# Kernel tuning notes

Hardware: AMD Instinct MI355X
Metric: run time of the kernel (lower is better)

## Reference

```python
import math
import jax, jax.numpy as jnp
from jax import lax

D_MODEL = 1024
BATCH = 8
SEQ = 4096
DEPTH = 2

CTX_LEN = 256
GRID_W = 64
Q_BLOCK = 128
ROPE_BASE = 10000.0
EPS = 1e-6

GQA_HEADS = 8
GQA_KV_HEADS = 2
GQA_HEAD_DIM = 64
MLA_HEADS = 8
MLA_Q_RANK = 256
MLA_KV_RANK = 128
MLA_NOPE_DIM = 64
MLA_ROPE_DIM = 32
MLA_V_DIM = 64
ATTN_WIDTH = GQA_HEADS * GQA_HEAD_DIM + MLA_HEADS * MLA_V_DIM
ATTN_SPLITS = (GQA_HEADS * GQA_HEAD_DIM, GQA_KV_HEADS * GQA_HEAD_DIM, GQA_KV_HEADS * GQA_HEAD_DIM,
               MLA_Q_RANK, MLA_KV_RANK, MLA_ROPE_DIM, ATTN_WIDTH)
ATTN_IN = (GQA_HEADS + 2 * GQA_KV_HEADS) * GQA_HEAD_DIM + MLA_Q_RANK + MLA_KV_RANK + MLA_ROPE_DIM + ATTN_WIDTH
HY_WIDTH = D_MODEL
HY_ORDER = 2
HY_SHORT = 3
HY_BANDS = 16
HY_EMB = 1 + 2 * HY_BANDS
HY_FFN = 64
HY_FAST_DECAY = 0.3
HY_SLOW_DECAY = 1.5
HY_DECAY_TARGET = 1e-2


def _f32(a):
    return a.astype(jnp.float32)


def split_cols(p, sizes):
    out, start = [], 0
    for n in sizes:
        out.append(p[..., start:start + n])
        start += n
    return out


def rms_norm(x, w):
    xf = _f32(x)
    y = xf * lax.rsqrt(jnp.mean(xf * xf, axis=-1, keepdims=True) + EPS)
    return (y * _f32(w)).astype(x.dtype)


def modulate(x, norm_w, shift, scale):
    return rms_norm(x, norm_w) * (1 + scale) + shift


def axial_rope_tables(n_tokens, rot_dim):
    n_rows = n_tokens // GRID_W
    rows = jnp.repeat(jnp.arange(n_rows, dtype=jnp.int32), GRID_W)
    cols = jnp.tile(jnp.arange(GRID_W, dtype=jnp.int32), n_rows)
    quarter = rot_dim // 4
    inv_freq = ROPE_BASE ** (-jnp.arange(quarter, dtype=jnp.float32) / quarter)
    ang_r = _f32(rows)[:, None] * inv_freq
    ang_c = _f32(cols)[:, None] * inv_freq
    return (jnp.cos(ang_r), jnp.sin(ang_r), jnp.cos(ang_c), jnp.sin(ang_c))


def rotate_pairs(x, cos, sin):
    a, b = jnp.split(x, 2, axis=-1)
    return jnp.concatenate([a * cos - b * sin, b * cos + a * sin], axis=-1)


def apply_axial_rope(x, tables):
    cr, sr, cc, sc = (t[:, None, :].astype(x.dtype) for t in tables)
    xr, xc = jnp.split(x, 2, axis=-1)
    return jnp.concatenate([rotate_pairs(xr, cr, sr), rotate_pairs(xc, cc, sc)], axis=-1)


def block_attention(q, k, v, scale):
    B, Lq, Hkv, G, d = q.shape
    nb = Lq // Q_BLOCK
    kf, vf = _f32(k), _f32(v)
    qb = jnp.moveaxis(q.reshape(B, nb, Q_BLOCK, Hkv, G, d), 1, 0)

    def one_block(qi):
        s = jnp.einsum("bqhgd,bkhd->bhgqk", _f32(qi), kf) * scale
        p = jax.nn.softmax(s, axis=-1)
        return jnp.einsum("bhgqk,bkhe->bqhge", p, vf)

    o = lax.map(one_block, qb)
    return jnp.moveaxis(o, 0, 1).reshape(B, Lq, Hkv * G, v.shape[-1]).astype(v.dtype)


def attn_project(h, w_in, q_norm_w, k_norm_w, cq_norm_w, ckv_norm_w, w_uq, w_ukv, rope_a, rope_m):
    B, L, _ = h.shape
    q_a, k_a, v_a, c_q, c_kv, k_pe, gate = split_cols(h @ w_in, ATTN_SPLITS)
    q_a = rms_norm(q_a.reshape(B, L, GQA_HEADS, GQA_HEAD_DIM), q_norm_w)
    k_a = rms_norm(k_a.reshape(B, L, GQA_KV_HEADS, GQA_HEAD_DIM), k_norm_w)
    v_a = v_a.reshape(B, L, GQA_KV_HEADS, GQA_HEAD_DIM)
    q_m = (rms_norm(c_q, cq_norm_w) @ w_uq).reshape(B, L, MLA_HEADS, MLA_NOPE_DIM + MLA_ROPE_DIM)
    kv_m = (rms_norm(c_kv, ckv_norm_w) @ w_ukv).reshape(B, L, MLA_HEADS, MLA_NOPE_DIM + MLA_V_DIM)
    q_nope, q_pe = q_m[..., :MLA_NOPE_DIM], q_m[..., MLA_NOPE_DIM:]
    k_nope, v_m = kv_m[..., :MLA_NOPE_DIM], kv_m[..., MLA_NOPE_DIM:]
    k_pe = k_pe.reshape(B, L, 1, MLA_ROPE_DIM)
    if rope_a is not None:
        q_a = apply_axial_rope(q_a, rope_a)
        k_a = apply_axial_rope(k_a, rope_a)
        q_pe = apply_axial_rope(q_pe, rope_m)
        k_pe = apply_axial_rope(k_pe, rope_m)
    q_m = jnp.concatenate([q_nope, q_pe], axis=-1)
    k_m = jnp.concatenate([k_nope, jnp.broadcast_to(k_pe, (B, L, MLA_HEADS, MLA_ROPE_DIM))], axis=-1)
    return q_a, k_a, v_a, q_m, k_m, v_m, gate


def attn_mixer(h_lat, h_ctx, w_in, q_norm_w, k_norm_w, cq_norm_w, ckv_norm_w, w_uq, w_ukv, w_out, with_ctx_out):
    L = h_lat.shape[1]
    rope_a = axial_rope_tables(L, GQA_HEAD_DIM)
    rope_m = axial_rope_tables(L, MLA_ROPE_DIM)
    lq_a, lk_a, lv_a, lq_m, lk_m, lv_m, l_gate = attn_project(
        h_lat, w_in, q_norm_w, k_norm_w, cq_norm_w, ckv_norm_w, w_uq, w_ukv, rope_a, rope_m)
    cq_a, ck_a, cv_a, cq_m, ck_m, cv_m, c_gate = attn_project(
        h_ctx, w_in, q_norm_w, k_norm_w, cq_norm_w, ckv_norm_w, w_uq, w_ukv, None, None)

    def mix(q_a, q_m, gate, k_a, v_a, k_m, v_m):
        B, Lq = q_a.shape[:2]
        o_a = block_attention(q_a.reshape(B, Lq, GQA_KV_HEADS, GQA_HEADS // GQA_KV_HEADS, GQA_HEAD_DIM),
                              k_a, v_a, GQA_HEAD_DIM ** -0.5)
        o_m = block_attention(q_m[:, :, :, None, :], k_m, v_m, (MLA_NOPE_DIM + MLA_ROPE_DIM) ** -0.5)
        o = jnp.concatenate([o_a.reshape(B, Lq, -1), o_m.reshape(B, Lq, -1)], axis=-1)
        return (o * jax.nn.silu(gate)) @ w_out

    y_lat = mix(lq_a, lq_m, l_gate,
                jnp.concatenate([ck_a, lk_a], axis=1), jnp.concatenate([cv_a, lv_a], axis=1),
                jnp.concatenate([ck_m, lk_m], axis=1), jnp.concatenate([cv_m, lv_m], axis=1))
    y_ctx = mix(cq_a, cq_m, c_gate, ck_a, cv_a, ck_m, cv_m) if with_ctx_out else None
    return y_lat, y_ctx


def hyena_filters(L, w1, b1, w2, b2, w3, b3, freq):
    t = jnp.linspace(0.0, 1.0, L, dtype=jnp.float32)[:, None]
    w = (2.0 * math.pi / L) * jnp.arange(L, dtype=jnp.float32)[:, None]
    bands = jnp.linspace(1e-4, HY_BANDS - 1, HY_BANDS, dtype=jnp.float32)
    emb = jnp.concatenate([t, jnp.cos(w * bands), -jnp.sin(w * bands)], axis=-1)
    hid = jnp.sin(_f32(freq) * (emb @ _f32(w1) + _f32(b1)))
    hid = jnp.sin(_f32(freq) * (hid @ _f32(w2) + _f32(b2)))
    h = (hid @ _f32(w3) + _f32(b3)).reshape(L, HY_ORDER, 2, HY_WIDTH)
    max_decay = math.log(HY_DECAY_TARGET) / HY_FAST_DECAY
    min_decay = math.log(HY_DECAY_TARGET) / HY_SLOW_DECAY
    deltas = jnp.linspace(min_decay, max_decay, HY_WIDTH, dtype=jnp.float32)
    h = h * jnp.exp(-t * jnp.abs(deltas))[:, None, None, :]
    fwd, bwd = h[:, :, 0], h[:, :, 1]
    kern = jnp.concatenate([fwd, jnp.zeros((1, HY_ORDER, HY_WIDTH), jnp.float32), bwd[:0:-1]], axis=0)
    kern = kern / jnp.sum(jnp.abs(kern), axis=0, keepdims=True)
    return jnp.fft.rfft(kern, axis=0)


def long_conv(u, k_f, skip):
    L = u.shape[1]
    uf = _f32(u)
    y = jnp.fft.irfft(jnp.fft.rfft(uf, n=2 * L, axis=1) * k_f, n=2 * L, axis=1)[:, :L]
    return (y + uf * _f32(skip)).astype(u.dtype)


def short_conv(u, w, b):
    L = u.shape[1]
    pad = HY_SHORT // 2
    up = jnp.pad(u, ((0, 0), (pad, pad), (0, 0)))
    return sum(up[:, j:j + L] * w[j] for j in range(HY_SHORT)) + b


def hyena_mixer(h, w_in, conv_w, conv_b, f_w1, f_b1, f_w2, f_b2, f_w3, f_b3, freq, skip, w_out):
    L = h.shape[1]
    p = h @ w_in
    u = short_conv(p[..., :(HY_ORDER + 1) * HY_WIDTH], conv_w, conv_b)
    gate = p[..., (HY_ORDER + 1) * HY_WIDTH:]
    parts = jnp.split(u, HY_ORDER + 1, axis=-1)
    k_f = hyena_filters(L, f_w1, f_b1, f_w2, f_b2, f_w3, f_b3, freq)
    z = parts[0]
    for o in range(HY_ORDER):
        z = parts[o + 1] * long_conv(z, k_f[:, o], skip[o])
    return (z * jax.nn.silu(gate)) @ w_out


def setup_inputs(seed: int = 0) -> dict:
    key = jax.random.key(seed)
    ks = jax.random.split(key, 32)
    n_attn = (DEPTH + 1) // 2
    n_hy = DEPTH // 2
    f32 = jnp.float32

    def nrm(k, shape, fan_in):
        return jax.random.normal(k, shape, f32) * fan_in ** -0.5

    def gain(k, shape):
        return 1.0 + 0.05 * jax.random.normal(k, shape, f32)

    def small(k, shape, s=0.02):
        return s * jax.random.normal(k, shape, f32)

    return {
        "x": jax.random.normal(ks[0], (BATCH, SEQ, D_MODEL), f32),
        "c": jax.random.normal(ks[1], (BATCH, D_MODEL), f32),
        "ctx": jax.random.normal(ks[2], (BATCH, CTX_LEN, D_MODEL), f32),
        "c_ctx": jax.random.normal(ks[3], (D_MODEL,), f32),
        "ada_w": nrm(ks[4], (DEPTH, D_MODEL, 3 * D_MODEL), D_MODEL),
        "ada_b": small(ks[5], (DEPTH, 3 * D_MODEL)),
        "norm_w": gain(ks[6], (DEPTH, D_MODEL)),
        "attn_w_in": nrm(ks[7], (n_attn, D_MODEL, ATTN_IN), D_MODEL),
        "attn_q_norm": gain(ks[8], (n_attn, GQA_HEAD_DIM)),
        "attn_k_norm": gain(ks[9], (n_attn, GQA_HEAD_DIM)),
        "mla_q_norm": gain(ks[10], (n_attn, MLA_Q_RANK)),
        "mla_kv_norm": gain(ks[11], (n_attn, MLA_KV_RANK)),
        "mla_w_uq": nrm(ks[12], (n_attn, MLA_Q_RANK, MLA_HEADS * (MLA_NOPE_DIM + MLA_ROPE_DIM)), MLA_Q_RANK),
        "mla_w_ukv": nrm(ks[13], (n_attn, MLA_KV_RANK, MLA_HEADS * (MLA_NOPE_DIM + MLA_V_DIM)), MLA_KV_RANK),
        "attn_w_out": nrm(ks[14], (n_attn, ATTN_WIDTH, D_MODEL), ATTN_WIDTH),
        "hy_w_in": nrm(ks[15], (n_hy, D_MODEL, (HY_ORDER + 2) * HY_WIDTH), D_MODEL),
        "hy_conv_w": nrm(ks[16], (n_hy, HY_SHORT, (HY_ORDER + 1) * HY_WIDTH), HY_SHORT),
        "hy_conv_b": small(ks[17], (n_hy, (HY_ORDER + 1) * HY_WIDTH)),
        "hy_ffn_w1": nrm(ks[18], (n_hy, HY_EMB, HY_FFN), HY_EMB),
        "hy_ffn_b1": small(ks[19], (n_hy, HY_FFN), 0.1),
        "hy_ffn_w2": nrm(ks[20], (n_hy, HY_FFN, HY_FFN), HY_FFN),
        "hy_ffn_b2": small(ks[21], (n_hy, HY_FFN), 0.1),
        "hy_ffn_w3": nrm(ks[22], (n_hy, HY_FFN, HY_ORDER * 2 * HY_WIDTH), HY_FFN),
        "hy_ffn_b3": small(ks[23], (n_hy, HY_ORDER * 2 * HY_WIDTH), 0.1),
        "hy_freq": gain(ks[24], (n_hy, HY_FFN)),
        "hy_skip": small(ks[25], (n_hy, HY_ORDER, HY_WIDTH), 0.1),
        "hy_w_out": nrm(ks[26], (n_hy, HY_WIDTH, D_MODEL), HY_WIDTH),
        "final_norm_w": gain(ks[27], (D_MODEL,)),
    }


def reference(x, c, ctx, c_ctx, ada_w, ada_b, norm_w, attn_w_in, attn_q_norm, attn_k_norm,
              mla_q_norm, mla_kv_norm, mla_w_uq, mla_w_ukv, attn_w_out, hy_w_in, hy_conv_w, hy_conv_b,
              hy_ffn_w1, hy_ffn_b1, hy_ffn_w2, hy_ffn_b2, hy_ffn_w3, hy_ffn_b3, hy_freq, hy_skip,
              hy_w_out, final_norm_w):
    last_attn = (DEPTH - 1) - ((DEPTH - 1) % 2)
    s_lat = jax.nn.silu(c)
# ... rest of the reference not shown
```

## Files before the change

### kernel.hip

```cpp
#include <hip/hip_runtime.h>
#include <hip/hip_cooperative_groups.h>
#include <cstdio>
#include <cstdint>
namespace cg = cooperative_groups;

#ifndef MK_LAUNCHES
#define MK_LAUNCHES 1
#endif

#ifndef PROBE_REPEAT
#define PROBE_REPEAT -1
#endif
#ifndef DBG_SKIP
#define DBG_SKIP 0
#endif
#define DEV __device__ __forceinline__
typedef unsigned short bf16_t;
typedef short bf16x8 __attribute__((ext_vector_type(8)));
typedef short s16x4 __attribute__((ext_vector_type(4)));
typedef float f32x16 __attribute__((ext_vector_type(16)));
typedef float f32x4 __attribute__((ext_vector_type(4)));
typedef float f32x2 __attribute__((ext_vector_type(2)));
typedef unsigned u32x4 __attribute__((ext_vector_type(4)));
typedef unsigned u32x2 __attribute__((ext_vector_type(2)));
typedef __bf16 bf16x2_t __attribute__((ext_vector_type(2)));
#define LAS __attribute__((address_space(3)))

constexpr int NB = 8, SEQ = 4096, DM = 1024, CTXL = 256, LK = SEQ + CTXL;
constexpr int NTOK = NB * SEQ, NCTX = NB * CTXL, NALL = NTOK + NCTX;
constexpr int AIN = 2208, AINP = 2304;
constexpr float EPS = 1e-6f;
constexpr float LOG2E = 1.4426950408889634f;
constexpr float QSC_A = 0.125f * LOG2E;
constexpr float QSC_M = 0.10206207261596575f * LOG2E;

constexpr size_t MiB = 1ull << 20;
constexpr size_t WS_WIN = 0;
constexpr size_t WS_WUQ = 5 * MiB;
constexpr size_t WS_WUKV = 6 * MiB;
constexpr size_t WS_WOUT = 7 * MiB;
constexpr size_t WS_HWIN = 9 * MiB;
constexpr size_t WS_HWOUT = 17 * MiB;
constexpr size_t WS_W3 = 19 * MiB;
constexpr size_t WS_HID2 = 20 * MiB;
constexpr size_t WS_MOD0 = 21 * MiB;
constexpr size_t WS_MOD1 = WS_MOD0 + 9 * 3072 * 4;
constexpr size_t WS_SSUM = WS_MOD1 + 8 * 3072 * 4;
constexpr size_t WS_ROPE = WS_SSUM + 2048 * 4;
constexpr size_t WS_GR = 22 * MiB;
constexpr size_t WS_H0 = 64 * MiB;
constexpr size_t WS_PRAW = 136 * MiB;
constexpr size_t WS_QA = 297 * MiB;
constexpr size_t WS_KA = 329 * MiB;
constexpr size_t WS_VA = 338 * MiB;
constexpr size_t WS_CQN = 347 * MiB;
constexpr size_t WS_CKVN = 363 * MiB;
constexpr size_t WS_G = 372 * MiB;
constexpr size_t WS_QM = 64 * MiB;
constexpr size_t WS_KM = 136 * MiB;
constexpr size_t WS_VM = 190 * MiB;
constexpr size_t WS_OG = 226 * MiB;
constexpr size_t WS_H1 = 436 * MiB;
constexpr size_t WS_PT = 64 * MiB;
constexpr size_t WS_OG2 = 320 * MiB;
constexpr size_t WS_CTL = 500 * MiB;
constexpr size_t CTL_BYTES = 16384;
constexpr size_t WS_END = 500 * MiB + CTL_BYTES;
constexpr size_t WS2_KM = 436 * MiB;
constexpr size_t WS2_VM = 190 * MiB;
constexpr size_t WS2_OG = 226 * MiB;

constexpr int LDS_BYTES = 150 * 1024;

extern __shared__ __attribute__((aligned(16))) char lds_dyn[];
constexpr int LDS_WTAB = LDS_BYTES - 64 - 256;
__device__ __forceinline__ int lane_id() { int r; asm volatile("v_mbcnt_lo_u32_b32 %0, -1, 0\n\tv_mbcnt_hi_u32_b32 %0, -1, %0" : "=v"(r)); return r; }
__device__ __forceinline__ int hw_slot() { return (int)(__builtin_amdgcn_s_getreg((5 << 11) | 4) & 63u); }
__device__ __forceinline__ int wave_idx() { return __builtin_amdgcn_readfirstlane(*(volatile __attribute__((address_space(3))) int*)(__attribute__((address_space(3))) char*)(lds_dyn + LDS_WTAB + 4 * hw_slot())); }
#define TID() (wave_idx() * 64 + lane_id())

DEV float bf2f(bf16_t v) { return __uint_as_float(((unsigned)v) << 16); }
DEV unsigned pk2(float lo, float hi) { f32x2 v = {lo, hi}; bf16x2_t b = __builtin_convertvector(v, bf16x2_t); return __builtin_bit_cast(unsigned, b); }
DEV bf16_t f2bf(float f) { return (bf16_t)(pk2(f, 0.f) & 0xffffu); }
DEV float lo_bf(unsigned w) { return __uint_as_float(w << 16); }
DEV float hi_bf(unsigned w) { return __uint_as_float(w & 0xffff0000u); }
DEV int crow(int r, int hi) { return (r & 3) + 8 * (r >> 2) + 4 * hi; }
DEV float silu(float v) { return v * __builtin_amdgcn_rcpf(1.f + __expf(-v)); }
DEV void unpack8(const u32x4 w, float* v) { v[0] = lo_bf(w.x); v[1] = hi_bf(w.x); v[2] = lo_bf(w.y); v[3] = hi_bf(w.y); v[4] = lo_bf(w.z); v[5] = hi_bf(w.z); v[6] = lo_bf(w.w); v[7] = hi_bf(w.w); }
DEV u32x4 pack8(const float* v) { u32x4 w; w.x = pk2(v[0], v[1]); w.y = pk2(v[2], v[3]); w.z = pk2(v[4], v[5]); w.w = pk2(v[6], v[7]); return w; }

DEV float wave_sum(float v) {
#pragma unroll
    for (int o = 1; o < 64; o <<= 1) v += __shfl_xor(v, o);
    return v;
}
struct Params {
    const float *x, *c, *ctx, *c_ctx, *ada_w, *ada_b, *norm_w, *w_in, *q_norm, *k_norm, *cq_norm, *ckv_norm, *w_uq, *w_ukv, *w_out,
        *hy_w_in, *conv_w, *conv_b, *f_w1, *f_b1, *f_w2, *f_b2, *f_w3, *f_b3, *freq, *skip, *hy_w_out, *final_w;
    float* out; char* ws; int ph_lo, ph_hi;
};

constexpr int G_RS = 144;
constexpr int G_RB = 256 * G_RS, G_CB = 128 * G_RS, G_STAGE = G_RB + G_CB;
constexpr int T_RS = 576;

template <bool TR, class Epi>
DEV void gemm_tile(char* lds, const bf16_t* __restrict__ R, size_t ldr, const bf16_t* __restrict__ C, size_t ldc, int K, const Epi& epi, int ti0, int tj0) {
    const int tid = TID(), lane = tid & 63, wid = tid >> 6;
    const int wi = wid >> 1, wj = wid & 1, l31 = lane & 31, hi = lane >> 5;
    f32x16 acc[2][2];
#pragma unroll
    for (int a = 0; a < 2; ++a)
#pragma unroll
        for (int b = 0; b < 2; ++b)
#pragma unroll
            for (int r = 0; r < 16; ++r) acc[a][b][r] = 0.f;
    u32x4 rrX[4], rcX[2], rrY[4], rcY[2];
    const bf16_t* Rp; const bf16_t* Cp; int rl_off, cl_off;
    if (TR) { const int c = tid & 31, kr = tid >> 5; Rp = R + (size_t)kr * ldr + c * 8; rl_off = kr * T_RS + c * 16; }
    else { const int lr = tid >> 3, lc = tid & 7; Rp = R + (size_t)lr * ldr + lc * 8; rl_off = lr * G_RS + lc * 16; }
    { const int lr = tid >> 3, lc = tid & 7; Cp = C + (size_t)lr * ldc + lc * 8; cl_off = lr * G_RS + lc * 16; }
    const int nk = K / 64;
    int ra_off[2], cb_off[2];
#pragma unroll
    for (int t = 0; t < 2; ++t) {
        if (TR) { const int g1 = (lane >> 4) & 1, q = (lane & 15) >> 2, p = lane & 3; ra_off[t] = (8 * hi + q) * T_RS + (wi * 64 + t * 32 + 16 * g1 + 4 * p) * 2; }
        else ra_off[t] = (wi * 64 + t * 32 + l31) * G_RS + hi * 16;
        cb_off[t] = G_RB + (wj * 64 + t * 32 + l31) * G_RS + hi * 16;
    }
#define G_LOAD(kt, S) do { const int kk_ = (kt) < nk ? (kt) : nk - 1; \
        if (TR) { _Pragma("unroll") for (int p = 0; p < 4; ++p) rr##S[p] = *(const u32x4*)(Rp + ((size_t)kk_ * 64 + 16 * p) * ldr); } \
        else { _Pragma("unroll") for (int p = 0; p < 4; ++p) rr##S[p] = *(const u32x4*)(Rp + (size_t)(64 * p) * ldr + kk_ * 64); } \
        _Pragma("unroll") for (int p = 0; p < 2; ++p) rc##S[p] = *(const u32x4*)(Cp + (size_t)(64 * p) * ldc + kk_ * 64); } while (0)
#define G_STORE(buf, S) do { char* b_ = lds + (buf) * G_STAGE; \
        if (TR) { _Pragma("unroll") for (int p = 0; p < 4; ++p) *(u32x4*)(b_ + rl_off + 16 * p * T_RS) = rr##S[p]; } \
        else { _Pragma("unroll") for (int p = 0; p < 4; ++p) *(u32x4*)(b_ + rl_off + 64 * p * G_RS) = rr##S[p]; } \
        _Pragma("unroll") for (int p = 0; p < 2; ++p) *(u32x4*)(b_ + G_RB + cl_off + 64 * p * G_RS) = rc##S[p]; } while (0)
#define G_COMPUTE(buf) do { const char* b_ = lds + (buf) * G_STAGE; \
        _Pragma("unroll") for (int ks = 0; ks < 4; ++ks) { bf16x8 fa[2], fb[2]; \
            _Pragma("unroll") for (int t = 0; t < 2; ++t) { \
                if (TR) { \
                    const s16x4 lo = __builtin_bit_cast(s16x4, __builtin_amdgcn_ds_read_tr16_b64_v4i16((LAS s16x4*)(b_ + ra_off[t] + ks * 16 * T_RS))); \
                    const s16x4 hh = __builtin_bit_cast(s16x4, __builtin_amdgcn_ds_read_tr16_b64_v4i16((LAS s16x4*)(b_ + ra_off[t] + (ks * 16 + 4) * T_RS))); \
                    fa[t] = (bf16x8){lo[0], lo[1], lo[2], lo[3], hh[0], hh[1], hh[2], hh[3]}; \
                } else fa[t] = *(const bf16x8*)(b_ + ra_off[t] + ks * 32); \
                fb[t] = *(const bf16x8*)(b_ + cb_off[t] + ks * 32); } \
            _Pragma("unroll") for (int a = 0; a < 2; ++a) _Pragma("unroll") for (int b = 0; b < 2; ++b) acc[a][b] = __builtin_amdgcn_mfma_f32_32x32x16_bf16(fa[a], fb[b], acc[a][b], 0, 0, 0); } } while (0)
    G_LOAD(0, X); G_LOAD(1, Y); G_STORE(0, X);
    __syncthreads();
    for (int kt = 0; kt < nk; kt += 2) {
        G_LOAD(kt + 2, X);
        G_COMPUTE(0);
        G_STORE(1, Y);
        __syncthreads();
        if (kt + 1 >= nk) break;
        G_LOAD(kt + 3, Y);
        G_COMPUTE(1);
        G_STORE(0, X);
        __syncthreads();
    }
#undef G_LOAD
#undef G_STORE
#undef G_COMPUTE
#pragma unroll
    for (int a = 0; a < 2; ++a)
#pragma unroll
        for (int b = 0; b < 2; ++b) epi(ti0 + wi * 64 + a * 32, tj0 + wj * 64 + b * 32, acc[a][b], l31, hi);
}

template <bool TR, class Epi>
DEV void gemm_phase(char* lds, const bf16_t* R, size_t ldr, const bf16_t* C, size_t ldc, int nI, int nJ, int K, const Epi& epi) {
    const int tI = nI / 256, tJ = nJ / 128, nt = tI * tJ;
    for (int t = blockIdx.x; t < nt; t += gridDim.x) {
        const int ti = t / tJ, tj = t % tJ;
        gemm_tile<TR, Epi>(lds, R + (size_t)ti * 256 * ldr, ldr, C + (size_t)tj * 128 * ldc, ldc, K, epi, ti * 256, tj * 128);
    }
}

struct EpiRaw {
    bf16_t* O; size_t ld;
    DEV void operator()(int i0, int j0, const f32x16& a, int l31, int hi) const {
#pragma unroll
        for (int r = 0; r < 16; ++r) O[(size_t)(i0 + crow(r, hi)) * ld + j0 + l31] = f2bf(a[r]);
    }
};
struct EpiUq {
    bf16_t* QM; const float* cos32; const float* sin32;
    DEV void operator()(int i0, int j0, const f32x16& a, int l31, int hi) const {
        const bool pe = (j0 % 96) == 64;
        const int fi = l31 & 7; const bool colang = (l31 & 16) != 0; const bool bpart = (l31 & 8) != 0;
#pragma unroll
        for (int r = 0; r < 16; ++r) {
            const int tok = i0 + crow(r, hi); float v = a[r];
            const float o = __shfl_xor(v, 8);
            if (pe) { const int l = tok & (SEQ - 1); const int pos = colang ? (l & 63) : (l >> 6);
                const float cs = cos32[pos * 8 + fi], sn = sin32[pos * 8 + fi];
                v = bpart ? (v * cs + o * sn) : (v * cs - o * sn); }
            QM[(size_t)tok * 768 + j0 + l31] = f2bf(v * QSC_M);
        }
    }
};
struct EpiUkv {
    bf16_t* KM; bf16_t* VM;
    DEV void operator()(int i0, int j0, const f32x16& a, int l31, int hi) const {
        const int h = j0 >> 7, e = (j0 & 127) + l31;
#pragma unroll
        for (int r = 0; r < 16; ++r) { const size_t row = (size_t)(i0 + crow(r, hi));
            if (e < 64) KM[row * 768 + h * 96 + e] = f2bf(a[r]); else VM[row * 512 + h * 64 + (e - 64)] = f2bf(a[r]); }
    }
};
struct EpiRes {
    const float* base; float* out; const float* mod; float gmul;
    DEV void operator()(int i0, int j0, const f32x16& a, int l31, int hi) const {
        const int b = i0 >> 12; const float g = mod[b * 3072 + 2048 + j0 + l31] * gmul;
#pragma unroll
        for (int h8 = 0; h8 < 2; ++h8) { float bv[8];
#pragma unroll
            for (int r = 0; r < 8; ++r) bv[r] = base[(size_t)(i0 + crow(8 * h8 + r, hi)) * DM + j0 + l31];
#pragma unroll
            for (int r = 0; r < 8; ++r) out[(size_t)(i0 + crow(8 * h8 + r, hi)) * DM + j0 + l31] = bv[r] + g * a[8 * h8 + r]; }
    }
};
struct EpiPT {
    bf16_t* PT;
    DEV void operator()(int i0, int j0, const f32x16& a, int l31, int hi) const {
        const int b = j0 >> 12, l = (j0 & 4095) + l31;
#pragma unroll
        for (int r = 0; r < 16; ++r) PT[((size_t)(b * 4096 + i0 + crow(r, hi))) * 4096 + l] = f2bf(a[r]);
    }
};
struct EpiFilt {
    bf16_t* GR; const float* b3;
    DEV void operator()(int i0, int j0, const f32x16& a, int l31, int hi) const {
        const int t = j0 + l31; const float tn = (float)t * (1.0f / 4095.0f);
        const float dmin = -3.0701134573253945f, dmax = -15.350567286626973f;
#pragma unroll
        for (int r = 0; r < 16; ++r) {
            const int n = i0 + crow(r, hi); const int c = n & 1023, od = n >> 10, o = od >> 1, dir = od & 1;
            const float delta = fabsf(dmin + (float)c * ((dmax - dmin) / 1023.0f));
            const float v = (a[r] + b3[n]) * __expf(-tn * delta);
            bf16_t* g = GR + ((size_t)(o * 1024 + c)) * 8192;
            if (dir == 0) g[4096 - t] = f2bf(v);
            else { if (t == 0) g[0] = 0; else g[4096 + t] = f2bf(v); }
        }
    }
};
DEV void filt_sums(const Params& p) {
    const int wid = TID() >> 6, lane = TID() & 63; bf16_t* GR = (bf16_t*)(p.ws + WS_GR); float* ssum = (float*)(p.ws + WS_SSUM);
    for (int row = blockIdx.x * 8 + wid; row < 2048; row += gridDim.x * 8) {
        bf16_t* g = GR + (size_t)row * 8192; float s = 0.f;
        u32x4 w[16];
#pragma unroll
        for (int j = 0; j < 16; ++j) w[j] = *(const u32x4*)(g + (j * 64 + lane) * 8);
#pragma unroll
        for (int j = 0; j < 16; ++j) { float v[8]; unpack8(w[j], v);
            if (j == 0 && lane == 0) v[0] = 0.f;
#pragma unroll
            for (int e = 0; e < 8; ++e) s += fabsf(v[e]); }
        s = wave_sum(s);
        if (lane == 0) ssum[row] = s;
    }
}

namespace pg8 {
#define PG8_LAS __attribute__((address_space(3)))
typedef short bf16x8 __attribute__((ext_vector_type(8)));
typedef float f32x4 __attribute__((ext_vector_type(4)));
typedef unsigned u32x4 __attribute__((ext_vector_type(4)));
constexpr int BM = 256, BK = 64, HALF = 128, HTB = HALF * BK * 2  , STAGE_BYTES = 8 * HTB, NXCD = 8, WGM = 8;

__host__ __device__ __forceinline__ int lds_byte(int r, int c) { const int st = (r >> 4) * 2 + (c >> 5), rr = r & 15, cc = c & 31, ob = rr * 64 + cc * 2; return st * 1024 + (ob ^ (((ob >> 9) & 1) << 5)); }
__host__ __device__ __forceinline__ void stage_rc(int b, int& R, int& C) { const int st = b / 1024, sb = b % 1024, swz = sb ^ (((sb >> 9) & 1) << 5); R = (st >> 1) * 16 + swz / 64; C = (st & 1) * 32 + (swz % 64) / 2; }
__host__ __device__ __forceinline__ int perm32(int rho) { const int n = rho >> 4, i = rho & 15; return 8 * (i >> 2) + 4 * n + (i & 3); }

struct Unit { int pm, pn; };
struct Gemm { const bf16_t* A; const bf16_t* Bt; int M, N, K; };

struct StaticOrder {
    int nM, nN, nwg, G, c;
    __host__ __device__ void init(int M, int N, int G_, int c_) { nM = M / BM; nN = N / BM; nwg = nM * nN; G = G_; c = c_; }
    __host__ __device__ bool next(int i, Unit& u) const {
        const long L = (long)i * G + c; if (L >= nwg) return false;
        int wgid = (int)L; { const int q = nwg / NXCD, r = nwg % NXCD, xcd = wgid % NXCD, off = wgid / NXCD; wgid = (xcd < r ? xcd * (q + 1) : r * (q + 1) + (xcd - r) * q) + off; }
        const int nig = WGM * nN, gid = wgid / nig, fm = gid * WGM, gsz = (nM - fm) < WGM ? (nM - fm) : WGM;
        u.pm = fm + ((wgid % nig) % gsz); u.pn = (wgid % nig) / gsz; return true;
    }
    __device__ __forceinline__ void a_ready(const Unit&) const {}
    __device__ __forceinline__ void done(const Unit&) const {}
};

__device__ __forceinline__ unsigned cvt_pk_bf16(float lo, float hi) { unsigned r; asm volatile("v_cvt_pk_bf16_f32 %0, %1, %2" : "=v"(r) : "v"(lo), "v"(hi)); return r; }
typedef float f32x2 __attribute__((ext_vector_type(2)));

struct EpiBf16 {
    static constexpr bool PERM = true, AFTER_DRAIN = false;
    bf16_t* O; size_t ldc; int split_cols; size_t split_stride;
    __device__ __forceinline__ void operator()(const f32x4 (&acc)[2][2][4][2], const Unit& u, int wr, int wc, int fr, int fq) const {
        const int row0 = u.pm * BM + wr * 64 + fr; int colt = u.pn * BM; bf16_t* base = O;
        if (split_cols) { const int t = colt / split_cols; base += (size_t)t * split_stride; colt -= t * split_cols; }
        const int col0 = colt + wc * 32 + 8 * fq;
#pragma unroll
        for (int ai = 0; ai < 2; ++ai)
#pragma unroll
            for (int m = 0; m < 4; ++m) { bf16_t* rowp = base + (size_t)(row0 + ai * HALF + m * 16) * ldc + col0;
#pragma unroll
                for (int bj = 0; bj < 2; ++bj) { const f32x4 v0 = acc[ai][bj][m][0], v1 = acc[ai][bj][m][1];
                    u32x4 w; w.x = cvt_pk_bf16(v0[0], v0[1]); w.y = cvt_pk_bf16(v0[2], v0[3]); w.z = cvt_pk_bf16(v1[0], v1[1]); w.w = cvt_pk_bf16(v1[2], v1[3]);
                    *(u32x4*)(rowp + bj * HALF) = w; } }
    }
};

struct EpiUkvPg {
    static constexpr bool PERM = true, AFTER_DRAIN = false;
    bf16_t* KM; bf16_t* VM;
    __device__ __forceinline__ void operator()(const f32x4 (&acc)[2][2][4][2], const Unit& u, int wr, int wc, int fr, int fq) const {
        { const int ln = lane_id(); fr = ln & 15; fq = ln >> 4; }
        const int row0 = u.pm * BM + wr * 64 + fr; const int e0 = 32 * wc + 8 * fq;
        const bool isk = (wc < 2);
        bf16_t* base = isk ? KM + (size_t)row0 * 768 + 2 * u.pn * 96 + e0 : VM + (size_t)row0 * 512 + 2 * u.pn * 64 + (e0 - 64);
        const int ld = isk ? 768 : 512, hs = isk ? 96 : 64;
#pragma unroll
        for (int ai = 0; ai < 2; ++ai)
// ... 1051 lines not shown
#pragma unroll
                for (int r = 0; r < 8; ++r) vin[r] = cf{ina[tid + 512 * r], ina[4096 + tid + 512 * r]};
            }
            {
                cf v[16];
#pragma unroll
                for (int q = 0; q < 8; ++q) { const cf a = *(const cf*)(D0 + ffp(tid) + 4352 * q), b = *(const cf*)(D0 + ffp(tid) + 4352 * q + 34816);
                    const cf x0 = cmul(cadd(a, b), KS[q]), x1 = cmul(csub(a, b), KS[q + 8]);
                    v[q] = cf{x0.x, -x0.y}; v[q + 8] = cf{x1.x, -x1.y}; }
                fft_pass1_store(D1, v, tid);
                fft_pass23(D1, D0, lds + FF_T2, tid, T);
            }
            {
                float ya[8], yb[8];
#pragma unroll
                for (int e = 0; e < 8; ++e) { const cf a = *(const cf*)(D1 + 64 * tid + 8 * (tid >> 1) + 8 * e), b = *(const cf*)(D1 + 64 * tid + 8 * (tid >> 1) + 8 * e + 34816); ya[e] = (a.x + b.x) * (1.0f / 8192.0f); yb[e] = -(a.y + b.y) * (1.0f / 8192.0f); }
#pragma unroll
                for (int hb = 0; hb < 2; ++hb) { const int b = 2 * pr + hb; float* inp = IN + b * 4096 + n0; const float* yy = hb ? yb : ya;
                    float q[10]; unpack8(eraw[hb], q + 1); q[0] = lo_bf(ehalo[hb]); q[9] = hi_bf(ehalo[hb]);
                    const f32x4 u0 = eu[hb][0], u1 = eu[hb][1]; const float uu[8] = {u0.x, u0.y, u0.z, u0.w, u1.x, u1.y, u1.z, u1.w};
                    float z[8];
#pragma unroll
                    for (int e = 0; e < 8; ++e) { const float xc = w0 * q[e] + w1 * q[e + 1] + w2 * q[e + 2] + bias; z[e] = xc * (yy[e] + sk * uu[e]); }
                    if (o == 0) { *(f32x4*)inp = (f32x4){z[0], z[1], z[2], z[3]}; *(f32x4*)(inp + 4) = (f32x4){z[4], z[5], z[6], z[7]}; }
                    else { float gg[8]; unpack8(egate[hb], gg);
#pragma unroll
                        for (int e = 0; e < 8; ++e) z[e] *= silu(gg[e]);
                        *(u32x4*)(OG2 + ((size_t)(b * 1024 + c)) * 4096 + n0) = pack8(z); } }
            }
        }
        __syncthreads();
    }
}

#define XB_TMO      128
#define XB_XCNT(j)  (256  + 64 * (j))
#define XB_XSUB(j)  (1280 + 64 * (j))
#define XB_XGEN(j)  (2304 + 64 * (j))
#define XB_TOP      3328
#define XB_TOPGEN   3392
#define XCD_BAR_WORDS 3456
#define XB_SPIN_CAP (1u << 20)
DEV unsigned xb_ld(unsigned* p) { return __hip_atomic_load(p, __ATOMIC_RELAXED, __HIP_MEMORY_SCOPE_AGENT); }
DEV unsigned xb_add(unsigned* p, unsigned v) { return __hip_atomic_fetch_add(p, v, __ATOMIC_RELAXED, __HIP_MEMORY_SCOPE_AGENT); }
DEV unsigned xb_xcc_id() { return (unsigned)__builtin_amdgcn_s_getreg((3 << 11) | 20) & 0xFu; }
#define XB_SPIN(cond, bar) do { unsigned _sp = 0; while (cond) { __builtin_amdgcn_s_sleep(1); \
    if ((++_sp & 255u) == 0u) { if (xb_ld(&(bar)[XB_TMO])) break; if (_sp > XB_SPIN_CAP) { atomicAdd(&(bar)[XB_TMO], 1u); break; } } } } while (0)
struct XcdBarrier { unsigned* bar; unsigned x; volatile LAS unsigned* st; };
DEV XcdBarrier xcd_barrier_post(unsigned* bar, volatile LAS unsigned* st) {
    XcdBarrier b; b.bar = bar; b.x = xb_xcc_id(); b.st = st;
    if (TID() == 0) (void)xb_add(&bar[XB_XCNT(b.x)], 1u);
    return b;
}
DEV void xcd_barrier_complete(unsigned* bar, unsigned x, unsigned& nloc, unsigned& nx) {
    const unsigned G = gridDim.x * gridDim.y * gridDim.z;
    unsigned sum, cnt, mine, sp = 0u;
    for (;;) {
        sum = 0u; cnt = 0u; mine = 0u;
#pragma unroll
        for (unsigned j = 0; j < 16; ++j) { const unsigned c = xb_ld(&bar[XB_XCNT(j)]); sum += c; cnt += (c > 0u) ? 1u : 0u; mine = (j == x) ? c : mine; }
        if (sum == G) break;
        __builtin_amdgcn_s_sleep(1);
        if ((++sp & 255u) == 0u) { if (xb_ld(&bar[XB_TMO])) break; if (sp > XB_SPIN_CAP) { atomicAdd(&bar[XB_TMO], 1u); break; } }
    }
    nloc = mine > 0u ? mine : 1u; nx = cnt > 0u ? cnt : 1u;
}
DEV void xcd_barrier(const XcdBarrier& b) {
    asm volatile("s_waitcnt vmcnt(0)" ::: "memory");
    __syncthreads();
    if (TID() == 0) {
        unsigned* bar = b.bar;
        __builtin_amdgcn_s_waitcnt(0);
        unsigned nloc = b.st[0], nx = b.st[1];
        if (nloc == 0u) { xcd_barrier_complete(bar, b.x, nloc, nx); b.st[0] = nloc; b.st[1] = nx; }
        const unsigned old = xb_add(&bar[XB_XSUB(b.x)], 1u);
        const unsigned gen = old / nloc;
        if (old + 1u == (gen + 1u) * nloc) {
            __builtin_amdgcn_fence(__ATOMIC_RELEASE, "agent");
            asm volatile("s_waitcnt vmcnt(0)" ::: "memory");
            const unsigned og = xb_add(&bar[XB_TOP], 1u);
            const unsigned tg = og / nx;
            if (og + 1u == (tg + 1u) * nx) xb_add(&bar[XB_TOPGEN], 1u);
            else XB_SPIN(xb_ld(&bar[XB_TOPGEN]) == tg, bar);
            __builtin_amdgcn_fence(__ATOMIC_ACQUIRE, "agent");
            xb_add(&bar[XB_XGEN(b.x)], 1u);
            asm volatile("s_waitcnt vmcnt(0)" ::: "memory");
        } else {
            XB_SPIN(xb_ld(&bar[XB_XGEN(b.x)]) == gen, bar);
            __builtin_amdgcn_fence(__ATOMIC_ACQUIRE, "agent");
            asm volatile("s_waitcnt vmcnt(0)" ::: "memory");
        }
    }
    __syncthreads();
}

constexpr int NPHASE = 12;
__global__ void __launch_bounds__(512) fwd_kernel(Params p) {
    char* lds = lds_dyn;
    char* ws = p.ws;
    volatile LAS unsigned* bst = (volatile LAS unsigned*)(LAS char*)(lds + LDS_BYTES - 64);
    { const int t0 = threadIdx.x;
        if (t0 < 16) bst[t0] = 0u;
        if ((t0 & 63) == 0) *(volatile LAS int*)(LAS char*)(lds + LDS_WTAB + 4 * hw_slot()) = t0 >> 6; }
    __syncthreads();
    if (MK_LAUNCHES == 1) (void)xcd_barrier_post((unsigned*)(ws + WS_CTL), bst);
    if (MK_LAUNCHES == 1 && p.ph_hi > NPHASE) cg::this_grid().sync();
#define SEAM(k) do { if (MK_LAUNCHES == 1 && (k) + 1 < p.ph_hi) { XcdBarrier xb_; xb_.bar = (unsigned*)(p.ws + WS_CTL); xb_.x = xb_xcc_id(); xb_.st = (volatile LAS unsigned*)(LAS char*)(lds + LDS_BYTES - 64); xcd_barrier(xb_); } } while (0)
#ifndef PHASE_MASK
#define PHASE_MASK 0xFFF
#endif
#define IN(k) (((PHASE_MASK >> (k)) & 1) && p.ph_lo <= (k) && (k) < p.ph_hi)
#define REP(k) for (int rep_ = 0; rep_ < ((PROBE_REPEAT == (k)) ? 2 : 1); ++rep_)
    if (IN(0)) { REP(0) phase_prep(lds, p); SEAM(0); }
    if (IN(1)) {
        for (int rep_ = 0; rep_ < ((PROBE_REPEAT == 21) ? 2 : 1); ++rep_) {
        const bool dummy = (PROBE_REPEAT == 21 && rep_ == 0);
        EpiFilt ef{(bf16_t*)(ws + (dummy ? WS_PRAW : WS_GR)), p.f_b3};
        gemm_phase<false, EpiFilt>(lds, (const bf16_t*)(ws + WS_W3), 64, (const bf16_t*)(ws + WS_HID2), 64, 4096, 4096, 64, ef); }
        REP(1) phase_norm0(p); SEAM(1); }
    if (IN(2)) {
        REP(2) { pg8::Gemm g{(const bf16_t*)(ws + WS_H0), (const bf16_t*)(ws + WS_WIN), NALL, AINP, DM}; pg8::StaticOrder S; S.init(NALL, AINP, (int)gridDim.x, (int)blockIdx.x);
            pg8::EpiBf16 E{(bf16_t*)(ws + WS_PRAW), (size_t)AINP, 0, 0};
            pg8::gemm_phase<pg8::EpiBf16, pg8::StaticOrder, true, true>((PG8_LAS unsigned char*)lds, g, S, E); }
        SEAM(2); }
    if (IN(3)) { filt_sums(p); REP(3) phase_post(p); SEAM(3); }
    if (IN(4)) {
        const float* rp = (const float*)(ws + WS_ROPE);
        REP(4) {
        { pg8::Gemm g{(const bf16_t*)(ws + WS_CQN), (const bf16_t*)(ws + WS_WUQ), NTOK, 768, 256}; pg8::StaticOrder S; S.init(NTOK, 768, (int)gridDim.x, (int)blockIdx.x);
            pg8::EpiUqPg E{(bf16_t*)(ws + WS_QM), rp + 2048, rp + 2560, QSC_M};
            pg8::gemm_phase<pg8::EpiUqPg, pg8::StaticOrder, true, true>((PG8_LAS unsigned char*)lds, g, S, E); }
        int opq_ = 0; asm volatile("" : "+s"(opq_));
        if (opq_ == 0) { pg8::Gemm g{(const bf16_t*)(ws + WS_CKVN), (const bf16_t*)(ws + WS_WUKV), NALL, 1024, 128}; pg8::StaticOrder S; S.init(NALL, 1024, (int)gridDim.x, (int)blockIdx.x);
            pg8::EpiUkvPg E{(bf16_t*)(ws + WS2_KM), (bf16_t*)(ws + WS2_VM)};
            pg8::gemm_phase<pg8::EpiUkvPg, pg8::StaticOrder, true, true>((PG8_LAS unsigned char*)lds, g, S, E); } }
        SEAM(4); }
    if (IN(5)) { REP(5) phase_attn(lds, p); SEAM(5); }
    if (IN(6)) {
        REP(6) { pg8::Gemm g{(const bf16_t*)(ws + WS2_OG), (const bf16_t*)(ws + WS_WOUT), NTOK, DM, DM}; pg8::StaticOrder S; S.init(NTOK, DM, (int)gridDim.x, (int)blockIdx.x);
            pg8::EpiResF32 E{p.x, p.out, (const float*)(ws + WS_MOD0), (DBG_SKIP & 1) ? 0.f : 1.f};
            pg8::gemm_phase<pg8::EpiResF32, pg8::StaticOrder, true, true>((PG8_LAS unsigned char*)lds, g, S, E); }
        SEAM(6); }
    if (IN(7)) { REP(7) phase_norm1(p); SEAM(7); }
    if (IN(8)) {
        REP(8) { pg8::Gemm g{(const bf16_t*)(ws + WS_HWIN), (const bf16_t*)(ws + WS_H1), 4096, NTOK, DM}; pg8::StaticOrder S; S.init(4096, NTOK, (int)gridDim.x, (int)blockIdx.x);
            pg8::EpiBf16 E{(bf16_t*)(ws + WS_PT), (size_t)4096, 4096, (size_t)4096 * 4096};
            pg8::gemm_phase<pg8::EpiBf16, pg8::StaticOrder, true, true>((PG8_LAS unsigned char*)lds, g, S, E); }
        SEAM(8); }
    if (IN(9)) { FftTw T; fft_twiddles(T, lds, TID()); REP(9) for (int c = blockIdx.x; c < 1024; c += gridDim.x) fftconv_unit(lds, p, c, T); SEAM(9); }
    if (IN(10)) {
        REP(10) {
        EpiRes e{p.out, (PROBE_REPEAT == 10 && rep_ == 0) ? (float*)(ws + WS_PT) : p.out, (const float*)(ws + WS_MOD1), (DBG_SKIP & 2) ? 0.f : 1.f};
        const bf16_t* OG2 = (const bf16_t*)(ws + WS_OG2); const bf16_t* W = (const bf16_t*)(ws + WS_HWOUT);
        const int nt = (NTOK / 256) * (DM / 128);
        for (int t = blockIdx.x; t < nt; t += gridDim.x) { const int ti = t / 8, tj = t % 8; const int b = ti >> 4, l0 = (ti & 15) * 256;
            gemm_tile<true, EpiRes>(lds, OG2 + (size_t)b * 1024 * 4096 + l0, 4096, W + (size_t)tj * 128 * DM, DM, DM, e, ti * 256, tj * 128); }
        }
        SEAM(10); }
    if (IN(11)) { phase_final(p); }
#undef SEAM
#undef IN
}

extern "C" void kernel_launch(void* const* d_in, const int* in_sizes, int n_in, void* d_out, int out_size, void* d_ws, size_t ws_size, hipStream_t stream) {
    static int grid = 0;
    if (grid == 0) {
        if (n_in != 28 || out_size != NTOK * DM || ws_size < WS_END) { fprintf(stderr, "kernel_launch: unexpected shapes n_in %d out %d ws %zu\n", n_in, out_size, ws_size); grid = -1; return; }
        int dev = 0, cus = 0, per_cu = 0;
        hipGetDevice(&dev); hipDeviceGetAttribute(&cus, hipDeviceAttributeMultiprocessorCount, dev);
        if (hipFuncSetAttribute((const void*)fwd_kernel, hipFuncAttributeMaxDynamicSharedMemorySize, LDS_BYTES) != hipSuccess) { fprintf(stderr, "hipFuncSetAttribute failed\n"); grid = -1; return; }
        hipOccupancyMaxActiveBlocksPerMultiprocessor(&per_cu, (const void*)fwd_kernel, 512, LDS_BYTES);
        if (per_cu < 1) { fprintf(stderr, "occupancy query says %d\n", per_cu); per_cu = 1; }
        grid = cus * 1;
        (void)hipGetLastError();
    }
    if (grid < 0) return;
    Params p{};
    const float** pp = (const float**)&p;
    for (int i = 0; i < 28; ++i) pp[i] = (const float*)d_in[i];
    p.out = (float*)d_out; p.ws = (char*)d_ws;
#if MK_LAUNCHES == 1
    if (hipMemsetAsync((char*)d_ws + WS_CTL, 0, CTL_BYTES, stream) != hipSuccess) { fprintf(stderr, "memset failed\n"); return; }
    p.ph_lo = 0; p.ph_hi = NPHASE;
    void* args[] = {&p};
    hipError_t e = hipLaunchCooperativeKernel((const void*)fwd_kernel, dim3(grid), dim3(512), args, LDS_BYTES, stream);
    if (e != hipSuccess) fprintf(stderr, "cooperative launch failed: %s (grid %d)\n", hipGetErrorString(e), grid);
#else
    for (int k = 0; k < NPHASE; ++k) { p.ph_lo = k; p.ph_hi = k + 1; hipLaunchKernelGGL(fwd_kernel, dim3(grid), dim3(512), LDS_BYTES, stream, p); }
#endif
}
```

Baseline: 2.192 ms.

## Use 256x256 transposed GEMM tile for Hyena output projection

```diff
diff --git a/kernel.hip b/kernel.hip
--- a/kernel.hip
+++ b/kernel.hip
@@ -168,6 +168,65 @@
         for (int b = 0; b < 2; ++b) epi(ti0 + wi * 64 + a * 32, tj0 + wj * 64 + b * 32, acc[a][b], l31, hi);
 }
 
+
+constexpr int G2_STAGE = 2 * G_RB;
+template <class Epi>
+DEV void gemm_tile256_tr(char* lds, const bf16_t* __restrict__ R, size_t ldr, const bf16_t* __restrict__ C, size_t ldc, int K, const Epi& epi, int ti0, int tj0) {
+    int tid = TID(); asm volatile("" : "+v"(tid));
+    const int lane = tid & 63, wid = __builtin_amdgcn_readfirstlane(tid >> 6), wi = wid >> 2, wj = wid & 3, l31 = lane & 31, hi = lane >> 5;
+    f32x16 acc[4][2];
+#pragma unroll
+    for (int a = 0; a < 4; ++a)
+#pragma unroll
+        for (int b = 0; b < 2; ++b)
+#pragma unroll
+            for (int r = 0; r < 16; ++r) acc[a][b][r] = 0.f;
+    u32x4 rr[4], rc[4];
+    const bf16_t* Rp; const bf16_t* Cp; int rl_off, cl_off;
+    { const int c = tid & 31, kr = tid >> 5; Rp = R + (size_t)kr * ldr + c * 8; rl_off = kr * T_RS + c * 16; }
+    { const int lr = tid >> 3, lc = tid & 7; Cp = C + (size_t)lr * ldc + lc * 8; cl_off = lr * G_RS + lc * 16; }
+    const int nk = K / 64;
+    int ra_off[4], cb_off[2];
+#pragma unroll
+    for (int t = 0; t < 4; ++t) { const int g1 = (lane >> 4) & 1, q = (lane & 15) >> 2, p = lane & 3; ra_off[t] = (8 * hi + q) * T_RS + (wi * 128 + t * 32 + 16 * g1 + 4 * p) * 2; }
+#pragma unroll
+    for (int t = 0; t < 2; ++t) cb_off[t] = G_RB + (wj * 64 + t * 32 + l31) * G_RS + hi * 16;
+#define G2_LOAD(kt) do { const int kk_ = (kt) < nk ? (kt) : nk - 1; \
+        _Pragma("unroll") for (int p = 0; p < 4; ++p) rr[p] = *(const u32x4*)(Rp + ((size_t)kk_ * 64 + 16 * p) * ldr); \
+        _Pragma("unroll") for (int p = 0; p < 4; ++p) rc[p] = *(const u32x4*)(Cp + (size_t)(64 * p) * ldc + kk_ * 64); } while (0)
+#define G2_STORE(buf) do { char* b_ = lds + (buf) * G2_STAGE; \
+        _Pragma("unroll") for (int p = 0; p < 4; ++p) *(u32x4*)(b_ + rl_off + 16 * p * T_RS) = rr[p]; \
+        _Pragma("unroll") for (int p = 0; p < 4; ++p) *(u32x4*)(b_ + G_RB + cl_off + 64 * p * G_RS) = rc[p]; } while (0)
+    G2_LOAD(0); G2_STORE(0);
+    __syncthreads();
+    for (int kt = 0; kt < nk; ++kt) {
+        G2_LOAD(kt + 1);
+        const char* b_ = lds + (kt & 1) * G2_STAGE;
+#pragma unroll
+        for (int ks = 0; ks < 4; ++ks) {
+            bf16x8 fa[4], fb[2];
+#pragma unroll
+            for (int t = 0; t < 4; ++t) {
+                const s16x4 lo = __builtin_bit_cast(s16x4, __builtin_amdgcn_ds_read_tr16_b64_v4i16((LAS s16x4*)(b_ + ra_off[t] + ks * 16 * T_RS)));
+                const s16x4 hh = __builtin_bit_cast(s16x4, __builtin_amdgcn_ds_read_tr16_b64_v4i16((LAS s16x4*)(b_ + ra_off[t] + (ks * 16 + 4) * T_RS)));
+                fa[t] = (bf16x8){lo[0], lo[1], lo[2], lo[3], hh[0], hh[1], hh[2], hh[3]}; }
+#pragma unroll
+            for (int t = 0; t < 2; ++t) fb[t] = *(const bf16x8*)(b_ + cb_off[t] + ks * 32);
+#pragma unroll
+            for (int a = 0; a < 4; ++a)
+#pragma unroll
+                for (int b = 0; b < 2; ++b) acc[a][b] = __builtin_amdgcn_mfma_f32_32x32x16_bf16(fa[a], fb[b], acc[a][b], 0, 0, 0);
+        }
+        G2_STORE((kt + 1) & 1);
+        __syncthreads();
+    }
+#undef G2_LOAD
+#undef G2_STORE
+#pragma unroll
+    for (int a = 0; a < 4; ++a)
+#pragma unroll
+        for (int b = 0; b < 2; ++b) epi(ti0 + wi * 128 + a * 32, tj0 + wj * 64 + b * 32, acc[a][b], l31, hi);
+}
 template <bool TR, class Epi>
 DEV void gemm_phase(char* lds, const bf16_t* R, size_t ldr, const bf16_t* C, size_t ldc, int nI, int nJ, int K, const Epi& epi) {
     const int tI = nI / 256, tJ = nJ / 128, nt = tI * tJ;
@@ -1525,9 +1584,9 @@
         REP(10) {
         EpiRes e{p.out, (PROBE_REPEAT == 10 && rep_ == 0) ? (float*)(ws + WS_PT) : p.out, (const float*)(ws + WS_MOD1), (DBG_SKIP & 2) ? 0.f : 1.f};
         const bf16_t* OG2 = (const bf16_t*)(ws + WS_OG2); const bf16_t* W = (const bf16_t*)(ws + WS_HWOUT);
-        const int nt = (NTOK / 256) * (DM / 128);
-        for (int t = blockIdx.x; t < nt; t += gridDim.x) { const int ti = t / 8, tj = t % 8; const int b = ti >> 4, l0 = (ti & 15) * 256;
-            gemm_tile<true, EpiRes>(lds, OG2 + (size_t)b * 1024 * 4096 + l0, 4096, W + (size_t)tj * 128 * DM, DM, DM, e, ti * 256, tj * 128); }
+        const int nt = (NTOK / 256) * (DM / 256);
+        for (int t = blockIdx.x; t < nt; t += gridDim.x) { const int ti = t / 4, tj = t % 4; const int b = ti >> 4, l0 = (ti & 15) * 256;
+            gemm_tile256_tr<EpiRes>(lds, OG2 + (size_t)b * 1024 * 4096 + l0, 4096, W + (size_t)tj * 256 * DM, DM, DM, e, ti * 256, tj * 256); }
         }
         SEAM(10); }
     if (IN(11)) { phase_final(p); }
```

Result: no change. 2.178 ms (-0.6%).
